# Kernel tuning notes

Measured on AMD Instinct MI355X. Metric: run time of the kernel, lower is better.

Reference implementation:

```python
"""Hybrid bidirectional encoder block: parallel gated merge of a bidirectional chunked GLA branch and a chunked
spatial-gating (gMLP) branch, adaLN-conditioned, pre-RMSNorm, plain residual, final RMSNorm.

Inputs:  x (BATCH, SEQ, D_MODEL) float32, c (BATCH, D_MODEL) float32, plus per-layer parameters stacked on a
leading DEPTH axis.
Output:  (BATCH, SEQ, D_MODEL).
"""
import jax, jax.numpy as jnp
from jax import lax

D_MODEL = 1024
BATCH = 16
SEQ = 2048
DEPTH = 1

GLA_HEADS = 4
GLA_DK = D_MODEL // 2
GLA_DV = D_MODEL
GLA_HK = GLA_DK // GLA_HEADS
GLA_HV = GLA_DV // GLA_HEADS
GLA_RANK = 16
GLA_TAU = 16.0
GLA_CHUNK = 64
LOG_DECAY_FLOOR = -1.25

GMLP_WIDTH = D_MODEL
GMLP_GROUPS = 8
GMLP_GC = GMLP_WIDTH // GMLP_GROUPS
GMLP_CHUNK = 128

EPS = 1e-6

IN_SPLITS = (GLA_DK, GLA_DK, GLA_DV, GLA_DV, GLA_RANK, GLA_RANK,
             GMLP_WIDTH, GMLP_WIDTH, GMLP_WIDTH, D_MODEL, D_MODEL)
IN_WIDTH = sum(IN_SPLITS)


def _split_cols(p, sizes):
    outs = []
    off = 0
    for s in sizes:
        outs.append(p[..., off:off + s])
        off += s
    return outs


def _rmsnorm(x, g):
    xf = x.astype(jnp.float32)
    r = lax.rsqrt(jnp.mean(xf * xf, axis=-1, keepdims=True) + EPS)
    return (xf * r).astype(x.dtype) * g


def _layernorm(x, g, b):
    xf = x.astype(jnp.float32)
    mu = jnp.mean(xf, axis=-1, keepdims=True)
    var = jnp.mean(jnp.square(xf - mu), axis=-1, keepdims=True)
    return ((xf - mu) * lax.rsqrt(var + EPS)).astype(x.dtype) * g + b


def _gla_chunked(q, k, v, log_a, strict):
    """One-direction gated linear attention, chunked form.
    q, k, log_a: (B, H, S, dk); v: (B, H, S, dv); all float32.
    Recurrence S_t = diag(a_t) S_{t-1} + k_t^T v_t, o_t = q_t S_t (strict=False),
    or o_t = q_t (S_t - k_t^T v_t) excluding the diagonal term (strict=True)."""
    B, H, S, dk = q.shape
    dv = v.shape[-1]
    C = GLA_CHUNK
    N = S // C
    q = q.reshape(B, H, N, C, dk)
    k = k.reshape(B, H, N, C, dk)
    v = v.reshape(B, H, N, C, dv)
    b = jnp.cumsum(log_a.reshape(B, H, N, C, dk), axis=3)
    b_last = b[:, :, :, -1:, :]
    q_t = q * jnp.exp(b)
    k_t = k * jnp.exp(-b)
    k_end = k * jnp.exp(b_last - b)
    mask = jnp.tril(jnp.ones((C, C), dtype=bool), k=-1 if strict else 0)
    attn = jnp.where(mask, jnp.einsum('bhntd,bhnsd->bhnts', q_t, k_t), 0.0)
    o_intra = jnp.einsum('bhnts,bhnsv->bhntv', attn, v)
    chunk_kv = jnp.einsum('bhnsd,bhnsv->bhndv', k_end, v)
    chunk_decay = jnp.exp(b_last[:, :, :, 0, :])

    def step(state, inp):
        d, kv = inp
        return d[..., None] * state + kv, state

    init = jnp.zeros((B, H, dk, dv), dtype=q.dtype)
    _, states = lax.scan(step, init, (jnp.moveaxis(chunk_decay, 2, 0), jnp.moveaxis(chunk_kv, 2, 0)))
    states = jnp.moveaxis(states, 0, 2)
    o_inter = jnp.einsum('bhntd,bhndv->bhntv', q_t, states)
    return (o_intra + o_inter).reshape(B, H, S, dv)


def _layer(x, c, norm_g, w_ada, b_ada, w_in, alpha_fw_w, alpha_fw_b, alpha_bw_w, alpha_bw_b,
           gla_norm_g, gmlp_ln_g, gmlp_ln_b, gmlp_ws, gmlp_bs, w_br_gla, w_br_gmlp, w_out):
    B, S, _ = x.shape
    mod = jax.nn.silu(c) @ w_ada + b_ada
    shift, scale, gate = jnp.split(mod, 3, axis=-1)
    h = _rmsnorm(x, norm_g) * (1.0 + scale[:, None, :]) + shift[:, None, :]

    p = h @ w_in
    (q, k, v, z_gla, ra_f, ra_b, u, vs, z_gmlp, m_gla, m_gmlp) = _split_cols(p, IN_SPLITS)

    def heads(t, hd):
        return t.reshape(B, S, GLA_HEADS, hd).transpose(0, 2, 1, 3).astype(jnp.float32)

    log_a_f = jnp.maximum(jax.nn.log_sigmoid(ra_f @ alpha_fw_w + alpha_fw_b) / GLA_TAU, LOG_DECAY_FLOOR)
    log_a_b = jnp.maximum(jax.nn.log_sigmoid(ra_b @ alpha_bw_w + alpha_bw_b) / GLA_TAU, LOG_DECAY_FLOOR)
    qh = heads(q, GLA_HK) * (GLA_HK ** -0.5)
    kh = heads(k, GLA_HK)
    vh = heads(v, GLA_HV)
    laf = heads(log_a_f, GLA_HK)
    lab = heads(log_a_b, GLA_HK)
    flip = lambda t: jnp.flip(t, axis=2)
    o_fw = _gla_chunked(qh, kh, vh, laf, strict=False)
    o_bw = flip(_gla_chunked(flip(qh), flip(kh), flip(vh), flip(lab), strict=True))
    o = o_fw + o_bw
    o = o * lax.rsqrt(jnp.mean(o * o, axis=-1, keepdims=True) + EPS) * gla_norm_g[None, :, None, :]
    o = o.transpose(0, 2, 1, 3).reshape(B, S, GLA_DV).astype(x.dtype)
    y_gla = (o * jax.nn.silu(z_gla)) @ w_br_gla

    u = jax.nn.gelu(u, approximate=False)
    vs = _layernorm(jax.nn.gelu(vs, approximate=False), gmlp_ln_g, gmlp_ln_b)
    vs = vs.reshape(B, S // GMLP_CHUNK, GMLP_CHUNK, GMLP_GROUPS, GMLP_GC)
    sg = jnp.einsum('gts,bnsgc->bntgc', gmlp_ws, vs) + gmlp_bs.T[None, None, :, :, None]
    sg = sg.reshape(B, S, GMLP_WIDTH)
    y_gmlp = (u * sg * jax.nn.silu(z_gmlp)) @ w_br_gmlp

    merged = jax.nn.sigmoid(m_gla) * y_gla + jax.nn.sigmoid(m_gmlp) * y_gmlp
    return x + gate[:, None, :] * (merged @ w_out)


def setup_inputs(seed: int = 0) -> dict:
    key = jax.random.key(seed)
    ks = jax.random.split(key, 20)
    D = D_MODEL
    nrm = lambda k, shape, s: jax.random.normal(k, shape, dtype=jnp.float32) * s
    return {
        'x': nrm(ks[0], (BATCH, SEQ, D), 1.0),
        'c': nrm(ks[1], (BATCH, D), 1.0),
        'norm_g': 1.0 + nrm(ks[2], (DEPTH, D), 0.02),
        'w_ada': nrm(ks[3], (DEPTH, D, 3 * D), 0.5 * D ** -0.5),
        'b_ada': nrm(ks[4], (DEPTH, 3 * D), 0.02),
        'w_in': nrm(ks[5], (DEPTH, D, IN_WIDTH), D ** -0.5),
        'alpha_fw_w': nrm(ks[6], (DEPTH, GLA_RANK, GLA_DK), GLA_RANK ** -0.5),
        'alpha_fw_b': nrm(ks[7], (DEPTH, GLA_DK), 0.1),
        'alpha_bw_w': nrm(ks[8], (DEPTH, GLA_RANK, GLA_DK), GLA_RANK ** -0.5),
        'alpha_bw_b': nrm(ks[9], (DEPTH, GLA_DK), 0.1),
        'gla_norm_g': 1.0 + nrm(ks[10], (DEPTH, GLA_HEADS, GLA_HV), 0.02),
        'gmlp_ln_g': 1.0 + nrm(ks[11], (DEPTH, GMLP_WIDTH), 0.02),
        'gmlp_ln_b': nrm(ks[12], (DEPTH, GMLP_WIDTH), 0.02),
        'gmlp_ws': nrm(ks[13], (DEPTH, GMLP_GROUPS, GMLP_CHUNK, GMLP_CHUNK), GMLP_CHUNK ** -0.5),
        'gmlp_bs': 1.0 + nrm(ks[14], (DEPTH, GMLP_GROUPS, GMLP_CHUNK), 0.02),
        'w_br_gla': nrm(ks[15], (DEPTH, GLA_DV, D), GLA_DV ** -0.5),
        'w_br_gmlp': nrm(ks[16], (DEPTH, GMLP_WIDTH, D), GMLP_WIDTH ** -0.5),
        'w_out': nrm(ks[17], (DEPTH, D, D), D ** -0.5),
        'final_g': 1.0 + nrm(ks[18], (D,), 0.02),
    }


def reference(x, c, norm_g, w_ada, b_ada, w_in, alpha_fw_w, alpha_fw_b, alpha_bw_w, alpha_bw_b,
              gla_norm_g, gmlp_ln_g, gmlp_ln_b, gmlp_ws, gmlp_bs, w_br_gla, w_br_gmlp, w_out, final_g):
    h = x
    for l in range(DEPTH):
        h = _layer(h, c, norm_g[l], w_ada[l], b_ada[l], w_in[l],
                   alpha_fw_w[l], alpha_fw_b[l], alpha_bw_w[l], alpha_bw_b[l],
                   gla_norm_g[l], gmlp_ln_g[l], gmlp_ln_b[l], gmlp_ws[l], gmlp_bs[l],
                   w_br_gla[l], w_br_gmlp[l], w_out[l])
    return _rmsnorm(h, final_g)
```

## Files before the change

### kernel.hip

```cpp
#include <hip/hip_runtime.h>
#include <hip/hip_cooperative_groups.h>
#include <cstdio>
#include <cstdint>
namespace cg = cooperative_groups;
namespace pg8 {
#define PG8_LAS __attribute__((address_space(3)))
typedef unsigned short bf16_t;
typedef short bf16x8 __attribute__((ext_vector_type(8)));
typedef float f32x4 __attribute__((ext_vector_type(4)));
typedef unsigned u32x4 __attribute__((ext_vector_type(4)));
constexpr int BM = 256, BK = 64, HALF = 128, HTB = HALF * BK * 2  , STAGE_BYTES = 8 * HTB, NXCD = 8, WGM = 8;

__host__ __device__ __forceinline__ int lds_byte(int r, int c) { const int st = (r >> 4) * 2 + (c >> 5), rr = r & 15, cc = c & 31, ob = rr * 64 + cc * 2; return st * 1024 + (ob ^ (((ob >> 9) & 1) << 5)); }
__host__ __device__ __forceinline__ void stage_rc(int b, int& R, int& C) { const int st = b / 1024, sb = b % 1024, swz = sb ^ (((sb >> 9) & 1) << 5); R = (st >> 1) * 16 + swz / 64; C = (st & 1) * 32 + (swz % 64) / 2; }
__host__ __device__ __forceinline__ int perm32(int rho) { const int n = rho >> 4, i = rho & 15; return 8 * (i >> 2) + 4 * n + (i & 3); }

struct Unit { int pm, pn; };
struct Gemm { const bf16_t* A; const bf16_t* Bt; int M, N, K; };

struct StaticOrder {
    int nM, nN, nwg, G, c;
    __host__ __device__ void init(int M, int N, int G_, int c_) { nM = M / BM; nN = N / BM; nwg = nM * nN; G = G_; c = c_; }
    __host__ __device__ bool next(int i, Unit& u) const {
        const long L = (long)i * G + c; if (L >= nwg) return false;
// ... 207 lines not shown
                    f32x4 v0 = acc[ai][bj][m][0] * (f32x4){bf_lo(g.x), bf_hi(g.x), bf_lo(g.y), bf_hi(g.y)}, v1 = acc[ai][bj][m][1] * (f32x4){bf_lo(g.z), bf_hi(g.z), bf_lo(g.w), bf_hi(g.w)};
                    if (!FIRST) { const u32x4 p = *(const u32x4*)(mg + off); v0 += (f32x4){bf_lo(p.x), bf_hi(p.x), bf_lo(p.y), bf_hi(p.y)}; v1 += (f32x4){bf_lo(p.z), bf_hi(p.z), bf_lo(p.w), bf_hi(p.w)}; }
                    *(u32x4*)(mg + off) = pack8(v0, v1); }
    }
};
struct EpiOut {
    static constexpr bool PERM = false, AFTER_DRAIN = false;
    const float* x; const float* gate; float* out;
    __device__ __forceinline__ void operator()(const f32x4 (&acc)[2][2][4][2], const Unit& u, int wr, int wc, int fr, int fq) const {
        const int row0 = u.pm * BM + wr * 64 + fr, c0 = u.pn * BM + wc * 32 + 4 * fq;
#pragma unroll
        for (int ai = 0; ai < 2; ++ai)
#pragma unroll
            for (int m = 0; m < 4; ++m) { const int row = row0 + ai * HALF + m * 16; const float* gp = gate + (size_t)(row >> 11) * 3072;
#pragma unroll
                for (int bj = 0; bj < 2; ++bj)
#pragma unroll
                    for (int n = 0; n < 2; ++n) { const int c = c0 + bj * HALF + 16 * n; const size_t off = (size_t)row * 1024 + c;
                        *(f32x4*)(out + off) = *(const f32x4*)(x + off) + *(const f32x4*)(gp + c) * acc[ai][bj][m][n]; } }
    }
};
}

#ifndef REP_P2
#define REP_P2 1
#endif
#ifndef REP_GLA
#define REP_GLA 1
#endif
#ifndef REP_P45
#define REP_P45 1
#endif
#ifndef PG8_SP2
#define PG8_SP2 true
#endif
#ifndef PG8_ALIGN
#define PG8_ALIGN true
#endif
#define LAS __attribute__((address_space(3)))
typedef unsigned short bf16;
typedef float f32x4 __attribute__((ext_vector_type(4)));
typedef short bf16x8 __attribute__((ext_vector_type(8)));
typedef unsigned u32x4 __attribute__((ext_vector_type(4)));
typedef unsigned u32x2 __attribute__((ext_vector_type(2)));
constexpr int NWAVES = 8, NTHR = 512;
constexpr int D = 1024, NB = 16, S = 2048, M = NB * S, NINP = 8448  , NIN_SRC = 8224;
constexpr float EPS = 1e-6f;
constexpr size_t MiB = 1u << 20;
constexpr size_t WS_MOD = 1 * MiB;
constexpr size_t WS_WIN = 2 * MiB, WS_WG = 19 * MiB, WS_WM = 21 * MiB, WS_WO = 23 * MiB;
constexpr size_t WS_RA = 26 * MiB;
constexpr size_t WS_Q = 32 * MiB, WS_K = 64 * MiB, WS_V = 96 * MiB, WS_SZ = 160 * MiB, WS_UG = 224 * MiB, WS_GV = 288 * MiB, WS_SMG = 352 * MiB, WS_SMM = 416 * MiB, WS_END = 480 * MiB;
constexpr size_t WS_MG = WS_Q;
constexpr int LDS_BYTES = 147456;

__device__ __forceinline__ unsigned pk2(float lo, float hi) { return pg8::cvt_pk_bf16(lo, hi); }
__device__ __forceinline__ float bf_lo(unsigned w) { return __uint_as_float(w << 16); }
__device__ __forceinline__ float bf_hi(unsigned w) { return __uint_as_float(w & 0xffff0000u); }
__device__ __forceinline__ float bf2f(unsigned short h) { return __uint_as_float((unsigned)h << 16); }
__device__ __forceinline__ unsigned short f2bf(float f) { return (unsigned short)(pk2(f, 0.f) & 0xffffu); }
__device__ __forceinline__ float wave_sum(float v) {
#pragma unroll
    for (int o = 1; o < 64; o <<= 1) v += __shfl_xor(v, o);
    return v;
}
#define MFMA16(a, b, c) __builtin_amdgcn_mfma_f32_16x16x32_bf16((a), (b), (c), 0, 0, 0)

__device__ __forceinline__ void p0_mod(LAS unsigned char* lds, const float* c, const float* w_ada, const float* b_ada, float* mod, int blk, int tid) {
    LAS float* sc = (LAS float*)lds;
    LAS float* red = (LAS float*)(lds + 65536);
    for (int i = tid; i < NB * D; i += NTHR) { const float v = c[i]; sc[(i & (D - 1)) * 16 + (i >> 10)] = v / (1.0f + __expf(-v)); }
    __syncthreads();
    const int wave = tid >> 6, lane = tid & 63, col = 64 * blk + lane;
    float acc[16];
#pragma unroll
    for (int b = 0; b < 16; ++b) acc[b] = 0.f;
    for (int k0 = 0; k0 < 128; k0 += 32) {
        float w[32];
#pragma unroll
        for (int j = 0; j < 32; ++j) w[j] = w_ada[(size_t)(wave * 128 + k0 + j) * 3072 + col];
#pragma unroll
        for (int j = 0; j < 32; ++j) { const LAS f32x4* sp = (const LAS f32x4*)(sc + (wave * 128 + k0 + j) * 16);
#pragma unroll
            for (int q = 0; q < 4; ++q) { const f32x4 s4 = sp[q]; acc[4 * q] += s4[0] * w[j]; acc[4 * q + 1] += s4[1] * w[j]; acc[4 * q + 2] += s4[2] * w[j]; acc[4 * q + 3] += s4[3] * w[j]; } }
    }
#pragma unroll
    for (int b = 0; b < 16; ++b) red[(wave * 16 + b) * 64 + lane] = acc[b];
    __syncthreads();
    for (int o = tid; o < 1024; o += NTHR) { const int b = o >> 6, l = o & 63; float s = b_ada[64 * blk + l];
#pragma unroll
        for (int w = 0; w < 8; ++w) s += red[(w * 16 + b) * 64 + l];
        mod[(size_t)b * 3072 + 64 * blk + l] = s; }
    __syncthreads();
}
__device__ __forceinline__ void transpose_item(const float* W, int Nsrc, bf16* WT, int K, int dst_row0, int src_col0, int k0, LAS float* scr, int lane) {
    if (src_col0 >= 0) {
        float t[32];
#pragma unroll
        for (int i = 0; i < 32; ++i) { const int kk = 2 * i + (lane >> 5); t[i] = W[(size_t)(k0 + kk) * Nsrc + src_col0 + (lane & 31)]; }
#pragma unroll
        for (int i = 0; i < 32; ++i) { const int kk = 2 * i + (lane >> 5); scr[kk * 33 + (lane & 31)] = t[i]; }
    } else {
#pragma unroll 8
        for (int i = 0; i < 32; ++i) { const int kk = 2 * i + (lane >> 5); scr[kk * 33 + (lane & 31)] = 0.f; }
    }
    asm volatile("s_waitcnt vmcnt(0) lgkmcnt(0)" ::: "memory");
    const int c = lane & 7;
#pragma unroll
    for (int j = 0; j < 4; ++j) { const int n = (lane >> 3) + 8 * j; const LAS float* s = scr + (8 * c) * 33 + n;
        u32x4 o; o.x = pk2(s[0 * 33], s[1 * 33]); o.y = pk2(s[2 * 33], s[3 * 33]); o.z = pk2(s[4 * 33], s[5 * 33]); o.w = pk2(s[6 * 33], s[7 * 33]);
        *(u32x4*)(WT + (size_t)(dst_row0 + n) * K + k0 + 8 * c) = o; }
    asm volatile("s_waitcnt lgkmcnt(0)" ::: "memory");
}
__device__ __forceinline__ int win_src_block(int db) {
    if (db < 96) return db;
    if (db < 160) { const int T = (db - 96) >> 3, r = (db - 96) & 7; return r < 4 ? 97 + 4 * T + r : 161 + 4 * T + (r - 4); }
    if (db < 192) return 129 + (db - 160);
    if (db < 224) return 193 + (db - 192);
    if (db < 256) return 225 + (db - 224);
    if (db == 256) return 96;
    return -1;
}

struct Args {
    const float* in[19]; float* out; unsigned char* ws;
};

constexpr int G_Q = 0, G_K = 17408, G_KE = 34816, G_VT = 53248, G_P = 71680, G_ST = 80896, G_RA = 115712, G_EBL = 119808, G_CS = 120320, G_END = 122368;
static_assert(G_END <= LDS_BYTES, "GLA LDS map");
__device__ __forceinline__ void gla_item(LAS unsigned char* lds, const bf16* __restrict__ qb, const bf16* __restrict__ kb, const bf16* __restrict__ vb, const float* __restrict__ rab,
                                         const float* __restrict__ aw_p, const float* __restrict__ ab_p, bf16* __restrict__ ob, int b, int h, int dir, int vh, int tid) {
    const int lane = tid & 63, wave = __builtin_amdgcn_readfirstlane(tid >> 6), l15 = lane & 15, lg = lane >> 4;
    const int d = tid & 127, tq = tid >> 7;
    float aw[16];
#pragma unroll
    for (int r = 0; r < 16; ++r) aw[r] = aw_p[r * 512 + h * 128 + d];
    const float ab = ab_p[h * 128 + d];
    f32x4 st[8];
#pragma unroll
    for (int i = 0; i < 8; ++i) st[i] = (f32x4){0.f, 0.f, 0.f, 0.f};
    for (int i = tid; i < 34816 / 16; i += NTHR) *(LAS u32x4*)(lds + G_ST + i * 16) = (u32x4){0u, 0u, 0u, 0u};
    u32x4 rq[2], rk[2], rv[2]; f32x4 rr = (f32x4){0.f, 0.f, 0.f, 0.f};
    const size_t tokb = (size_t)b * S;
#define GLA_TOK(n, r) (tokb + (size_t)(dir ? (S - 1 - (64 * (n) + (r))) : (64 * (n) + (r))))
#define GLA_LOAD(n) do { \
        _Pragma("unroll") for (int i = 0; i < 2; ++i) { const int p = tid + 512 * i, row = p >> 4, c8 = p & 15; const size_t tok = GLA_TOK(n, row); \
            rq[i] = *(const u32x4*)(qb + tok * 512 + h * 128 + c8 * 8); rk[i] = *(const u32x4*)(kb + tok * 512 + h * 128 + c8 * 8); } \
        _Pragma("unroll") for (int i = 0; i < 2; ++i) { const int s = tid & 63, c8 = (tid >> 6) + 8 * i; const size_t tok = GLA_TOK(n, s); \
            rv[i] = *(const u32x4*)(vb + tok * 1024 + h * 256 + vh * 128 + c8 * 8); } \
        if (tid < 256) { const int row = tid >> 2, part = tid & 3; rr = *(const f32x4*)(rab + GLA_TOK(n, row) * 32 + dir * 16 + part * 4); } } while (0)
    GLA_LOAD(0);
    for (int n = 0; n < 32; ++n) {
#pragma unroll
        for (int i = 0; i < 2; ++i) { const int p = tid + 512 * i, row = p >> 4, c8 = p & 15;
            *(LAS u32x4*)(lds + G_Q + row * 272 + c8 * 16) = rq[i]; *(LAS u32x4*)(lds + G_K + row * 272 + c8 * 16) = rk[i]; }
#pragma unroll
        for (int i = 0; i < 2; ++i) { const int s = tid & 63, c8 = (tid >> 6) + 8 * i; LAS unsigned short* vt = (LAS unsigned short*)(lds + G_VT + (c8 * 8) * 144 + 2 * s);
            vt[0 * 72] = (unsigned short)(rv[i].x & 0xffffu); vt[1 * 72] = (unsigned short)(rv[i].x >> 16); vt[2 * 72] = (unsigned short)(rv[i].y & 0xffffu); vt[3 * 72] = (unsigned short)(rv[i].y >> 16);
            vt[4 * 72] = (unsigned short)(rv[i].z & 0xffffu); vt[5 * 72] = (unsigned short)(rv[i].z >> 16); vt[6 * 72] = (unsigned short)(rv[i].w & 0xffffu); vt[7 * 72] = (unsigned short)(rv[i].w >> 16); }
        if (tid < 256) { const int row = tid >> 2, part = tid & 3; *(LAS f32x4*)(lds + G_RA + (row * 16 + part * 4) * 4) = rr; }
        if (n + 1 < 32) GLA_LOAD(n + 1);
        __syncthreads();
        float bl[16]; float run = 0.f;
#pragma unroll
        for (int i = 0; i < 16; ++i) { const int jj = 16 * tq + i; const LAS f32x4* rp = (const LAS f32x4*)(lds + G_RA + jj * 64);
            const f32x4 r0 = rp[0], r1 = rp[1], r2 = rp[2], r3 = rp[3];
            float z = ab;
            z += r0[0] * aw[0]; z += r0[1] * aw[1]; z += r0[2] * aw[2]; z += r0[3] * aw[3]; z += r1[0] * aw[4]; z += r1[1] * aw[5]; z += r1[2] * aw[6]; z += r1[3] * aw[7];
            z += r2[0] * aw[8]; z += r2[1] * aw[9]; z += r2[2] * aw[10]; z += r2[3] * aw[11]; z += r3[0] * aw[12]; z += r3[1] * aw[13]; z += r3[2] * aw[14]; z += r3[3] * aw[15];
            const float ls = fminf(z, 0.f) - __logf(1.0f + __expf(-fabsf(z)));
            run += fmaxf(ls * 0.0625f, -1.25f); bl[i] = run; }
        ((LAS float*)(lds + G_CS))[tq * 128 + d] = run;
        __syncthreads();
        { const LAS float* cs = (const LAS float*)(lds + G_CS); const float c0 = cs[d], c1 = cs[128 + d], c2 = cs[256 + d], c3 = cs[384 + d];
          const float prefix = (tq > 0 ? c0 : 0.f) + (tq > 1 ? c1 : 0.f) + (tq > 2 ? c2 : 0.f), blast = (c0 + c1) + (c2 + c3);
          unsigned kew[8];
#pragma unroll
          for (int i = 0; i < 16; i += 2) {
              float kef[2];
#pragma unroll
              for (int e = 0; e < 2; ++e) { const int jj = 16 * tq + i + e; const float bb = bl[i + e] + prefix;
                  LAS unsigned short* qp = (LAS unsigned short*)(lds + G_Q + jj * 272 + 2 * d); LAS unsigned short* kp = (LAS unsigned short*)(lds + G_K + jj * 272 + 2 * d);
                  const float qv = bf2f(*qp), kv = bf2f(*kp);
                  *qp = f2bf(qv * __expf(bb)); *kp = f2bf(kv * __expf(-bb)); kef[e] = kv * __expf(blast - bb); }
              kew[i >> 1] = pk2(kef[0], kef[1]); }
          *(LAS u32x4*)(lds + G_KE + d * 144 + 32 * tq) = (u32x4){kew[0], kew[1], kew[2], kew[3]};
          *(LAS u32x4*)(lds + G_KE + d * 144 + 32 * tq + 16) = (u32x4){kew[4], kew[5], kew[6], kew[7]};
          if (tq == 0) ((LAS float*)(lds + G_EBL))[d] = __expf(blast); }
        __syncthreads();
        { const int ti = wave >> 1;
#pragma unroll
          for (int u = 0; u < 2; ++u) { const int si = 2 * (wave & 1) + u; f32x4 acc = (f32x4){0.f, 0.f, 0.f, 0.f};
#pragma unroll
              for (int ks = 0; ks < 4; ++ks) { const bf16x8 a = *(const LAS bf16x8*)(lds + G_K + (16 * si + l15) * 272 + (32 * ks + 8 * lg) * 2);
                  const bf16x8 bq = *(const LAS bf16x8*)(lds + G_Q + (16 * ti + l15) * 272 + (32 * ks + 8 * lg) * 2); acc = MFMA16(a, bq, acc); }
              const int t = 16 * ti + l15, s0 = 16 * si + 4 * lg; float pv[4];
#pragma unroll
              for (int r = 0; r < 4; ++r) { const int s = s0 + r; const bool keep = dir ? (s < t) : (s <= t); pv[r] = keep ? acc[r] : 0.f; }
              *(LAS u32x2*)(lds + G_P + t * 144 + s0 * 2) = (u32x2){pk2(pv[0], pv[1]), pk2(pv[2], pv[3])}; } }
        __syncthreads();
        bf16x8 av[2], as[4];
#pragma unroll
        for (int ks = 0; ks < 2; ++ks) av[ks] = *(const LAS bf16x8*)(lds + G_VT + (16 * wave + l15) * 144 + (32 * ks + 8 * lg) * 2);
#pragma unroll
        for (int ks = 0; ks < 4; ++ks) as[ks] = *(const LAS bf16x8*)(lds + G_ST + (16 * wave + l15) * 272 + (32 * ks + 8 * lg) * 2);
#pragma unroll
        for (int tt = 0; tt < 4; ++tt) { f32x4 acc = (f32x4){0.f, 0.f, 0.f, 0.f};
#pragma unroll
            for (int ks = 0; ks < 2; ++ks) { const bf16x8 bp = *(const LAS bf16x8*)(lds + G_P + (16 * tt + l15) * 144 + (32 * ks + 8 * lg) * 2); acc = MFMA16(av[ks], bp, acc); }
#pragma unroll
            for (int ks = 0; ks < 4; ++ks) { const bf16x8 bq = *(const LAS bf16x8*)(lds + G_Q + (16 * tt + l15) * 272 + (32 * ks + 8 * lg) * 2); acc = MFMA16(as[ks], bq, acc); }
            const size_t tok = GLA_TOK(n, 16 * tt + l15);
            *(u32x2*)(ob + tok * 1024 + h * 256 + vh * 128 + 16 * wave + 4 * lg) = (u32x2){pk2(acc[0], acc[1]), pk2(acc[2], acc[3])}; }
#pragma unroll
        for (int dt = 0; dt < 8; ++dt) { const f32x4 e4 = *(const LAS f32x4*)(lds + G_EBL + (16 * dt + 4 * lg) * 4); st[dt] = st[dt] * e4;
#pragma unroll
            for (int ks = 0; ks < 2; ++ks) { const bf16x8 a = *(const LAS bf16x8*)(lds + G_KE + (16 * dt + l15) * 144 + (32 * ks + 8 * lg) * 2); st[dt] = MFMA16(a, av[ks], st[dt]); }
            *(LAS u32x2*)(lds + G_ST + (16 * wave + l15) * 272 + (16 * dt + 4 * lg) * 2) = (u32x2){pk2(st[dt][0], st[dt][1]), pk2(st[dt][2], st[dt][3])}; }
        __syncthreads();
    }
#undef GLA_LOAD
#undef GLA_TOK
}

constexpr int M_VNT = 0, M_WS = 34816, M_MU = 69632, M_RS = 70144;
__device__ __forceinline__ void gmlp_item(LAS unsigned char* lds, const bf16* __restrict__ gv, bf16* ug, const float* __restrict__ lng, const float* __restrict__ lnb,
                                          const float* __restrict__ wsp, const float* __restrict__ bsp, int item, int tid) {
    const int lane = tid & 63, wave = __builtin_amdgcn_readfirstlane(tid >> 6), l15 = lane & 15, lg = lane >> 4;
    const size_t T0 = (size_t)(item >> 4) * S + (size_t)(item & 15) * 128;
    LAS float* MU = (LAS float*)(lds + M_MU); LAS float* RS = (LAS float*)(lds + M_RS);
    for (int rr0 = 0; rr0 < 16; rr0 += 8) {
        u32x4 x0[8], x1[8];
#pragma unroll
        for (int u = 0; u < 8; ++u) { const u32x4* p = (const u32x4*)(gv + (T0 + 16 * wave + rr0 + u) * 1024); x0[u] = p[lane]; x1[u] = p[64 + lane]; }
#pragma unroll
        for (int u = 0; u < 8; ++u) { float s = 0.f, s2 = 0.f;
#define ACC2(w) do { const float a_ = bf_lo(w), b_ = bf_hi(w); s += a_ + b_; s2 += a_ * a_ + b_ * b_; } while (0)
            ACC2(x0[u].x); ACC2(x0[u].y); ACC2(x0[u].z); ACC2(x0[u].w); ACC2(x1[u].x); ACC2(x1[u].y); ACC2(x1[u].z); ACC2(x1[u].w);
#undef ACC2
            s = wave_sum(s); s2 = wave_sum(s2);
            const float mu = s * (1.0f / 1024.0f), var = fmaxf(s2 * (1.0f / 1024.0f) - mu * mu, 0.f);
            if (lane == 0) { MU[16 * wave + rr0 + u] = mu; RS[16 * wave + rr0 + u] = 1.0f / sqrtf(var + EPS); } }
    }
    u32x4 raw[4]; f32x4 w4[8];
    const int s_ = tid & 127;
#define GM_LOAD(g) do { \
        _Pragma("unroll") for (int i = 0; i < 4; ++i) { const int c8 = (tid >> 7) + 4 * i; raw[i] = *(const u32x4*)(gv + (T0 + s_) * 1024 + 128 * (g) + 8 * c8); } \
        _Pragma("unroll") for (int i = 0; i < 8; ++i) { const int p = tid + 512 * i, t = p >> 5, s4 = p & 31; w4[i] = *(const f32x4*)(wsp + ((size_t)(g) * 128 + t) * 128 + 4 * s4); } } while (0)
    GM_LOAD(0);
    __syncthreads();
    for (int g = 0; g < 8; ++g) {
        { const float mu = MU[s_], rs = RS[s_];
#pragma unroll
          for (int i = 0; i < 4; ++i) { const int c8 = (tid >> 7) + 4 * i;
              const f32x4 g0 = *(const f32x4*)(lng + 128 * g + 8 * c8), g1 = *(const f32x4*)(lng + 128 * g + 8 * c8 + 4), b0 = *(const f32x4*)(lnb + 128 * g + 8 * c8), b1 = *(const f32x4*)(lnb + 128 * g + 8 * c8 + 4);
              LAS unsigned short* vt = (LAS unsigned short*)(lds + M_VNT + (8 * c8) * 272 + 2 * s_);
              vt[0 * 136] = f2bf((bf_lo(raw[i].x) - mu) * rs * g0[0] + b0[0]); vt[1 * 136] = f2bf((bf_hi(raw[i].x) - mu) * rs * g0[1] + b0[1]);
              vt[2 * 136] = f2bf((bf_lo(raw[i].y) - mu) * rs * g0[2] + b0[2]); vt[3 * 136] = f2bf((bf_hi(raw[i].y) - mu) * rs * g0[3] + b0[3]);
              vt[4 * 136] = f2bf((bf_lo(raw[i].z) - mu) * rs * g1[0] + b1[0]); vt[5 * 136] = f2bf((bf_hi(raw[i].z) - mu) * rs * g1[1] + b1[1]);
              vt[6 * 136] = f2bf((bf_lo(raw[i].w) - mu) * rs * g1[2] + b1[2]); vt[7 * 136] = f2bf((bf_hi(raw[i].w) - mu) * rs * g1[3] + b1[3]); } }
#pragma unroll
        for (int i = 0; i < 8; ++i) { const int p = tid + 512 * i, t = p >> 5, s4 = p & 31;
            *(LAS u32x2*)(lds + M_WS + t * 272 + 8 * s4) = (u32x2){pk2(w4[i][0], w4[i][1]), pk2(w4[i][2], w4[i][3])}; }
        if (g + 1 < 8) GM_LOAD(g + 1);
        u32x2 uu[8]; float bias[8];
#pragma unroll
        for (int tt = 0; tt < 8; ++tt) { const int t = 16 * tt + l15; uu[tt] = *(const u32x2*)(ug + (T0 + t) * 1024 + 128 * g + 16 * wave + 4 * lg); bias[tt] = bsp[g * 128 + t]; }
        __syncthreads();
        bf16x8 a[4];
#pragma unroll
        for (int ks = 0; ks < 4; ++ks) a[ks] = *(const LAS bf16x8*)(lds + M_VNT + (16 * wave + l15) * 272 + (32 * ks + 8 * lg) * 2);
#pragma unroll
        for (int tt = 0; tt < 8; ++tt) { f32x4 acc = (f32x4){0.f, 0.f, 0.f, 0.f};
#pragma unroll
            for (int ks = 0; ks < 4; ++ks) { const bf16x8 bw = *(const LAS bf16x8*)(lds + M_WS + (16 * tt + l15) * 272 + (32 * ks + 8 * lg) * 2); acc = MFMA16(a[ks], bw, acc); }
            const int t = 16 * tt + l15;
            *(u32x2*)(ug + (T0 + t) * 1024 + 128 * g + 16 * wave + 4 * lg) = (u32x2){pk2((acc[0] + bias[tt]) * bf_lo(uu[tt].x), (acc[1] + bias[tt]) * bf_hi(uu[tt].x)), pk2((acc[2] + bias[tt]) * bf_lo(uu[tt].y), (acc[3] + bias[tt]) * bf_hi(uu[tt].y))}; }
        __syncthreads();
    }
#undef GM_LOAD
}

constexpr int MISC_OFF = 131072 + 320;
constexpr int CW_BAR = 4096;
constexpr size_t CTL_ZERO_BYTES = 65536;

#define XB_TMO      128
#define XB_XCNT(j)  (256  + 64 * (j))
#define XB_XSUB(j)  (1280 + 64 * (j))
#define XB_XGEN(j)  (2304 + 64 * (j))
#define XB_TOP      3328
#define XB_TOPGEN   3392
#define XCD_BAR_WORDS 3456
#define XB_SPIN_CAP (1u << 18)

__device__ __forceinline__ unsigned xb_ld(unsigned* p)              { return __hip_atomic_load(p, __ATOMIC_RELAXED, __HIP_MEMORY_SCOPE_AGENT); }
__device__ __forceinline__ unsigned xb_add(unsigned* p, unsigned v) { return __hip_atomic_fetch_add(p, v, __ATOMIC_RELAXED, __HIP_MEMORY_SCOPE_AGENT); }
__device__ __forceinline__ unsigned xb_xcc_id() { return (unsigned)__builtin_amdgcn_s_getreg((3 << 11) | 20) & 0xFu; }
#define XB_SPIN(cond, bar) do { unsigned _sp = 0; while (cond) { __builtin_amdgcn_s_sleep(1); \
    if ((++_sp & 255u) == 0u) { if (xb_ld(&(bar)[XB_TMO])) break; if (_sp > XB_SPIN_CAP) { atomicAdd(&(bar)[XB_TMO], 1u); break; } } } } while (0)

struct XcdBarrier {
    unsigned* bar; unsigned x;
    volatile LAS unsigned* st;
};

__device__ __forceinline__ XcdBarrier xcd_barrier_post(unsigned* bar, volatile LAS unsigned* st) {
    XcdBarrier b; b.bar = bar; b.x = xb_xcc_id(); b.st = st;
    if (threadIdx.x == 0) (void)xb_add(&bar[XB_XCNT(b.x)], 1u);
    return b;
}
__device__ __forceinline__ void xcd_barrier_complete(unsigned* bar, unsigned x, unsigned& nloc, unsigned& nx) {
    const unsigned G = gridDim.x * gridDim.y * gridDim.z;
    unsigned sum, cnt, mine, sp = 0u;
    for (;;) {
        sum = 0u; cnt = 0u; mine = 0u;
#pragma unroll
        for (unsigned j = 0; j < 16; ++j) { const unsigned c = xb_ld(&bar[XB_XCNT(j)]); sum += c; cnt += (c > 0u) ? 1u : 0u; mine = (j == x) ? c : mine; }
        if (sum == G) break;
        __builtin_amdgcn_s_sleep(1);
        if ((++sp & 255u) == 0u) { if (xb_ld(&bar[XB_TMO])) break; if (sp > XB_SPIN_CAP) { atomicAdd(&bar[XB_TMO], 1u); break; } }
    }
    nloc = mine > 0u ? mine : 1u; nx = cnt > 0u ? cnt : 1u;
}

__device__ __forceinline__ void xcd_barrier(const XcdBarrier& b) {
    asm volatile("s_waitcnt vmcnt(0)" ::: "memory");
    __syncthreads();
    if (threadIdx.x == 0) {
        unsigned* bar = b.bar;
        __builtin_amdgcn_s_waitcnt(0);
        unsigned nloc = b.st[0], nx = b.st[1];
        if (nloc == 0u) { xcd_barrier_complete(bar, b.x, nloc, nx); b.st[0] = nloc; b.st[1] = nx; }
        const unsigned old = xb_add(&bar[XB_XSUB(b.x)], 1u);
        const unsigned gen = old / nloc;
        if (old + 1u == (gen + 1u) * nloc) {
// ... 196 lines not shown
```

Before: 1.295 ms.

## Pipeline GLA chunk prep with wave-specialized double buffering and restage gMLP via LDS

Restructures the GLA chunk loop. Half the waves now compute the next chunk's decay cumsum and q/k scaling (using MFMA for the alpha projection plus a DPP prefix scan) while the other half run the output and state-update MFMAs on the current chunk, with Q/K double-buffered in LDS. The running state stays in registers instead of round-tripping through LDS, and output tiles are staged in LDS for coalesced stores. The gMLP item now loads the gate tensor with coalesced vector reads into LDS and uses ds_read_tr16 transposed reads for the A operand. In exchange, LDS use grows, and the alpha projection input is split into bf16 hi/lo parts, which changes numerics slightly.

```diff
diff --git a/kernel.hip b/kernel.hip
--- a/kernel.hip
+++ b/kernel.hip
@@ -283,7 +283,7 @@
 constexpr size_t WS_RA = 26 * MiB;
 constexpr size_t WS_Q = 32 * MiB, WS_K = 64 * MiB, WS_V = 96 * MiB, WS_SZ = 160 * MiB, WS_UG = 224 * MiB, WS_GV = 288 * MiB, WS_SMG = 352 * MiB, WS_SMM = 416 * MiB, WS_END = 480 * MiB;
 constexpr size_t WS_MG = WS_Q;
-constexpr int LDS_BYTES = 147456;
+constexpr int LDS_BYTES = 163840;
 
 __device__ __forceinline__ unsigned pk2(float lo, float hi) { return pg8::cvt_pk_bf16(lo, hi); }
 __device__ __forceinline__ float bf_lo(unsigned w) { return __uint_as_float(w << 16); }
@@ -357,104 +357,142 @@
     const float* in[19]; float* out; unsigned char* ws;
 };
 
-constexpr int G_Q = 0, G_K = 17408, G_KE = 34816, G_VT = 53248, G_P = 71680, G_ST = 80896, G_RA = 115712, G_EBL = 119808, G_CS = 120320, G_END = 122368;
-static_assert(G_END <= LDS_BYTES, "GLA LDS map");
+constexpr int G_Q0 = 0, G_K0 = 17408, G_QKB = 34816  , G_KT0 = 69632, G_KTB = 18432, G_VT = 106496, G_P = 124928, G_RA = 134144, G_EBL0 = 138240, G_EBLB = 512, G_OS = 139264  , G_END = 156672;
+static_assert(G_END <= LDS_BYTES - 128, "GLA LDS map");
+#define DPP_ROW_SHR(x, n) __builtin_bit_cast(float, __builtin_amdgcn_update_dpp(0, __builtin_bit_cast(int, (x)), 0x110 + (n), 0xf, 0xf, true))
+__device__ __forceinline__ void gla_A(LAS unsigned char* lds, int buf, const bf16x8 awf, const float (&abv)[4], int wave, int lane, int l15, int lg) {
+    constexpr float LOG2E = 1.4426950408889634f;
+    LAS unsigned char* Qb_ = lds + G_Q0 + buf * G_QKB; LAS unsigned char* Kb_ = lds + G_K0 + buf * G_QKB; LAS unsigned char* KTb = lds + G_KT0 + buf * G_KTB;
+    float b2[4][4];
+#pragma unroll
+    for (int tt = 0; tt < 4; ++tt) { const bf16x8 bfr = *(const LAS bf16x8*)(lds + G_RA + (16 * tt + l15) * 64 + 16 * lg);
+        const f32x4 zz = MFMA16(awf, bfr, ((f32x4){0.f, 0.f, 0.f, 0.f}));
+#pragma unroll
+        for (int r = 0; r < 4; ++r) { const float z = zz[r] + abv[r];
+            const float e = __builtin_amdgcn_exp2f(-fabsf(z) * LOG2E), l2 = __builtin_amdgcn_logf(1.0f + e);
+            float x = fmaxf((fminf(z, 0.f) * LOG2E - l2) * 0.0625f, -1.25f * LOG2E);
+            x += DPP_ROW_SHR(x, 1); x += DPP_ROW_SHR(x, 2); x += DPP_ROW_SHR(x, 4); x += DPP_ROW_SHR(x, 8);
+            b2[tt][r] = x; } }
+    float blast[4];
+#pragma unroll
+    for (int r = 0; r < 4; ++r) { const float t0 = __shfl(b2[0][r], lane | 15), t1 = __shfl(b2[1][r], lane | 15), t2 = __shfl(b2[2][r], lane | 15), t3 = __shfl(b2[3][r], lane | 15);
+        b2[1][r] += t0; b2[2][r] += t0 + t1; b2[3][r] += (t0 + t1) + t2; blast[r] = (t0 + t1) + (t2 + t3); }
+    if (l15 == 0) *(LAS f32x4*)(lds + G_EBL0 + buf * G_EBLB + (16 * wave + 4 * lg) * 4) = (f32x4){__builtin_amdgcn_exp2f(blast[0]), __builtin_amdgcn_exp2f(blast[1]), __builtin_amdgcn_exp2f(blast[2]), __builtin_amdgcn_exp2f(blast[3])};
+#pragma unroll
+    for (int tt = 0; tt < 4; ++tt) { const int t = 16 * tt + l15;
+        LAS u32x2* qp = (LAS u32x2*)(Qb_ + t * 272 + (16 * wave + 4 * lg) * 2); LAS u32x2* kp = (LAS u32x2*)(Kb_ + t * 272 + (16 * wave + 4 * lg) * 2);
+        const u32x2 q2 = *qp, k2 = *kp;
+        const float e0 = __builtin_amdgcn_exp2f(b2[tt][0]), e1 = __builtin_amdgcn_exp2f(b2[tt][1]), e2 = __builtin_amdgcn_exp2f(b2[tt][2]), e3 = __builtin_amdgcn_exp2f(b2[tt][3]);
+        const float n0 = __builtin_amdgcn_exp2f(-b2[tt][0]), n1 = __builtin_amdgcn_exp2f(-b2[tt][1]), n2 = __builtin_amdgcn_exp2f(-b2[tt][2]), n3 = __builtin_amdgcn_exp2f(-b2[tt][3]);
+        *qp = (u32x2){pk2(bf_lo(q2.x) * e0, bf_hi(q2.x) * e1), pk2(bf_lo(q2.y) * e2, bf_hi(q2.y) * e3)};
+        const unsigned kw0 = pk2(bf_lo(k2.x) * n0, bf_hi(k2.x) * n1), kw1 = pk2(bf_lo(k2.y) * n2, bf_hi(k2.y) * n3);
+        *kp = (u32x2){kw0, kw1};
+        LAS unsigned short* kt = (LAS unsigned short*)(KTb + (16 * wave + 4 * lg) * 144 + 2 * t);
+        kt[0] = (unsigned short)(kw0 & 0xffffu); kt[72] = (unsigned short)(kw0 >> 16); kt[144] = (unsigned short)(kw1 & 0xffffu); kt[216] = (unsigned short)(kw1 >> 16); }
+}
+__device__ __forceinline__ void gla_CD(LAS unsigned char* lds, int buf, f32x4 (&st)[8], int wave, int l15, int lg) {
+    const LAS unsigned char* Qb_ = lds + G_Q0 + buf * G_QKB; const LAS unsigned char* KTb = lds + G_KT0 + buf * G_KTB;
+    bf16x8 av[2], as[4];
+#pragma unroll
+    for (int ks = 0; ks < 2; ++ks) av[ks] = *(const LAS bf16x8*)(lds + G_VT + (16 * wave + l15) * 144 + (32 * ks + 8 * lg) * 2);
+#pragma unroll
+    for (int ks = 0; ks < 4; ++ks) { const u32x4 w = (u32x4){pk2(st[2 * ks][0], st[2 * ks][1]), pk2(st[2 * ks][2], st[2 * ks][3]), pk2(st[2 * ks + 1][0], st[2 * ks + 1][1]), pk2(st[2 * ks + 1][2], st[2 * ks + 1][3])};
+        as[ks] = __builtin_bit_cast(bf16x8, w); }
+#pragma unroll
+    for (int tt = 0; tt < 4; ++tt) { f32x4 acc = (f32x4){0.f, 0.f, 0.f, 0.f};
+#pragma unroll
+        for (int ks = 0; ks < 2; ++ks) { const bf16x8 bp = *(const LAS bf16x8*)(lds + G_P + (16 * tt + l15) * 144 + (32 * ks + 8 * lg) * 2); acc = MFMA16(av[ks], bp, acc); }
+#pragma unroll
+        for (int ks = 0; ks < 4; ++ks) { const LAS unsigned char* qa = Qb_ + (16 * tt + l15) * 272 + (32 * ks + 4 * lg) * 2;
+            const u32x2 lo = *(const LAS u32x2*)qa, hi = *(const LAS u32x2*)(qa + 32);
+            acc = MFMA16(as[ks], __builtin_bit_cast(bf16x8, ((u32x4){lo.x, lo.y, hi.x, hi.y})), acc); }
+        *(LAS u32x2*)(lds + G_OS + (16 * tt + l15) * 272 + (16 * wave + 4 * lg) * 2) = (u32x2){pk2(acc[0], acc[1]), pk2(acc[2], acc[3])}; }
+#pragma unroll
+    for (int dt = 0; dt < 8; ++dt) { const f32x4 e4 = *(const LAS f32x4*)(lds + G_EBL0 + buf * G_EBLB + (16 * dt + 4 * lg) * 4);
+#pragma unroll
+        for (int ks = 0; ks < 2; ++ks) { const bf16x8 a = *(const LAS bf16x8*)(KTb + (16 * dt + l15) * 144 + (32 * ks + 8 * lg) * 2); st[dt] = MFMA16(a, av[ks], st[dt]); }
+        st[dt] = st[dt] * e4; }
+}
 __device__ __forceinline__ void gla_item(LAS unsigned char* lds, const bf16* __restrict__ qb, const bf16* __restrict__ kb, const bf16* __restrict__ vb, const float* __restrict__ rab,
                                          const float* __restrict__ aw_p, const float* __restrict__ ab_p, bf16* __restrict__ ob, int b, int h, int dir, int vh, int tid) {
     const int lane = tid & 63, wave = __builtin_amdgcn_readfirstlane(tid >> 6), l15 = lane & 15, lg = lane >> 4;
-    const int d = tid & 127, tq = tid >> 7;
-    float aw[16];
-#pragma unroll
-    for (int r = 0; r < 16; ++r) aw[r] = aw_p[r * 512 + h * 128 + d];
-    const float ab = ab_p[h * 128 + d];
+    bf16x8 awf;
+#pragma unroll
+    for (int j = 0; j < 8; ++j) awf[j] = (short)f2bf(aw_p[(8 * (lg & 1) + j) * 512 + h * 128 + 16 * wave + l15]);
+    float abv[4];
+#pragma unroll
+    for (int r = 0; r < 4; ++r) abv[r] = ab_p[h * 128 + 16 * wave + 4 * lg + r];
     f32x4 st[8];
 #pragma unroll
     for (int i = 0; i < 8; ++i) st[i] = (f32x4){0.f, 0.f, 0.f, 0.f};
-    for (int i = tid; i < 34816 / 16; i += NTHR) *(LAS u32x4*)(lds + G_ST + i * 16) = (u32x4){0u, 0u, 0u, 0u};
     u32x4 rq[2], rk[2], rv[2]; f32x4 rr = (f32x4){0.f, 0.f, 0.f, 0.f};
-    const size_t tokb = (size_t)b * S;
+    const size_t tokb = (size_t)b * S; const int colbase = h * 256 + vh * 128;
 #define GLA_TOK(n, r) (tokb + (size_t)(dir ? (S - 1 - (64 * (n) + (r))) : (64 * (n) + (r))))
-#define GLA_LOAD(n) do { \
+#define GLA_LOAD_QK(n) do { \
         _Pragma("unroll") for (int i = 0; i < 2; ++i) { const int p = tid + 512 * i, row = p >> 4, c8 = p & 15; const size_t tok = GLA_TOK(n, row); \
             rq[i] = *(const u32x4*)(qb + tok * 512 + h * 128 + c8 * 8); rk[i] = *(const u32x4*)(kb + tok * 512 + h * 128 + c8 * 8); } \
+        if (tid < 256) { const int row = tid >> 2, part = tid & 3; rr = *(const f32x4*)(rab + GLA_TOK(n, row) * 32 + dir * 16 + part * 4); } } while (0)
+#define GLA_LOAD_V(n) do { \
         _Pragma("unroll") for (int i = 0; i < 2; ++i) { const int s = tid & 63, c8 = (tid >> 6) + 8 * i; const size_t tok = GLA_TOK(n, s); \
-            rv[i] = *(const u32x4*)(vb + tok * 1024 + h * 256 + vh * 128 + c8 * 8); } \
-        if (tid < 256) { const int row = tid >> 2, part = tid & 3; rr = *(const f32x4*)(rab + GLA_TOK(n, row) * 32 + dir * 16 + part * 4); } } while (0)
-    GLA_LOAD(0);
+            rv[i] = *(const u32x4*)(vb + tok * 1024 + colbase + c8 * 8); } } while (0)
+#define GLA_STORE_QK(buf) do { \
+        _Pragma("unroll") for (int i = 0; i < 2; ++i) { const int p = tid + 512 * i, row = p >> 4, c8 = p & 15; \
+            *(LAS u32x4*)(lds + G_Q0 + (buf) * G_QKB + row * 272 + c8 * 16) = rq[i]; *(LAS u32x4*)(lds + G_K0 + (buf) * G_QKB + row * 272 + c8 * 16) = rk[i]; } \
+        if (tid < 256) { const int row = tid >> 2, part = tid & 3; \
+            const unsigned h0 = pk2(rr[0], rr[1]), h1 = pk2(rr[2], rr[3]); \
+            const unsigned l0 = pk2(rr[0] - bf_lo(h0), rr[1] - bf_hi(h0)), l1 = pk2(rr[2] - bf_lo(h1), rr[3] - bf_hi(h1)); \
+            *(LAS u32x2*)(lds + G_RA + row * 64 + part * 8) = (u32x2){h0, h1}; *(LAS u32x2*)(lds + G_RA + row * 64 + 32 + part * 8) = (u32x2){l0, l1}; } } while (0)
+#define GLA_STORE_V() do { \
+        _Pragma("unroll") for (int i = 0; i < 2; ++i) { const int s = tid & 63, c8 = (tid >> 6) + 8 * i; LAS unsigned short* vt = (LAS unsigned short*)(lds + G_VT + (c8 * 8) * 144 + 2 * s); \
+            vt[0 * 72] = (unsigned short)(rv[i].x & 0xffffu); vt[1 * 72] = (unsigned short)(rv[i].x >> 16); vt[2 * 72] = (unsigned short)(rv[i].y & 0xffffu); vt[3 * 72] = (unsigned short)(rv[i].y >> 16); \
+            vt[4 * 72] = (unsigned short)(rv[i].z & 0xffffu); vt[5 * 72] = (unsigned short)(rv[i].z >> 16); vt[6 * 72] = (unsigned short)(rv[i].w & 0xffffu); vt[7 * 72] = (unsigned short)(rv[i].w >> 16); } } while (0)
+#define GLA_STORE_O(n) do { \
+        _Pragma("unroll") for (int i = 0; i < 2; ++i) { const int p = tid + 512 * i, row = p >> 4, c8 = p & 15; \
+            *(u32x4*)(ob + GLA_TOK(n, row) * 1024 + colbase + c8 * 8) = *(const LAS u32x4*)(lds + G_OS + row * 272 + c8 * 16); } } while (0)
+    GLA_LOAD_QK(0); GLA_LOAD_V(0);
+    GLA_STORE_QK(0); GLA_STORE_V();
+    GLA_LOAD_QK(1);
+    __syncthreads();
+    gla_A(lds, 0, awf, abv, wave, lane, l15, lg);
+    __syncthreads();
     for (int n = 0; n < 32; ++n) {
-#pragma unroll
-        for (int i = 0; i < 2; ++i) { const int p = tid + 512 * i, row = p >> 4, c8 = p & 15;
-            *(LAS u32x4*)(lds + G_Q + row * 272 + c8 * 16) = rq[i]; *(LAS u32x4*)(lds + G_K + row * 272 + c8 * 16) = rk[i]; }
-#pragma unroll
-        for (int i = 0; i < 2; ++i) { const int s = tid & 63, c8 = (tid >> 6) + 8 * i; LAS unsigned short* vt = (LAS unsigned short*)(lds + G_VT + (c8 * 8) * 144 + 2 * s);
-            vt[0 * 72] = (unsigned short)(rv[i].x & 0xffffu); vt[1 * 72] = (unsigned short)(rv[i].x >> 16); vt[2 * 72] = (unsigned short)(rv[i].y & 0xffffu); vt[3 * 72] = (unsigned short)(rv[i].y >> 16);
-            vt[4 * 72] = (unsigned short)(rv[i].z & 0xffffu); vt[5 * 72] = (unsigned short)(rv[i].z >> 16); vt[6 * 72] = (unsigned short)(rv[i].w & 0xffffu); vt[7 * 72] = (unsigned short)(rv[i].w >> 16); }
-        if (tid < 256) { const int row = tid >> 2, part = tid & 3; *(LAS f32x4*)(lds + G_RA + (row * 16 + part * 4) * 4) = rr; }
-        if (n + 1 < 32) GLA_LOAD(n + 1);
-        __syncthreads();
-        float bl[16]; float run = 0.f;
-#pragma unroll
-        for (int i = 0; i < 16; ++i) { const int jj = 16 * tq + i; const LAS f32x4* rp = (const LAS f32x4*)(lds + G_RA + jj * 64);
-            const f32x4 r0 = rp[0], r1 = rp[1], r2 = rp[2], r3 = rp[3];
-            float z = ab;
-            z += r0[0] * aw[0]; z += r0[1] * aw[1]; z += r0[2] * aw[2]; z += r0[3] * aw[3]; z += r1[0] * aw[4]; z += r1[1] * aw[5]; z += r1[2] * aw[6]; z += r1[3] * aw[7];
-            z += r2[0] * aw[8]; z += r2[1] * aw[9]; z += r2[2] * aw[10]; z += r2[3] * aw[11]; z += r3[0] * aw[12]; z += r3[1] * aw[13]; z += r3[2] * aw[14]; z += r3[3] * aw[15];
-            const float ls = fminf(z, 0.f) - __logf(1.0f + __expf(-fabsf(z)));
-            run += fmaxf(ls * 0.0625f, -1.25f); bl[i] = run; }
-        ((LAS float*)(lds + G_CS))[tq * 128 + d] = run;
-        __syncthreads();
-        { const LAS float* cs = (const LAS float*)(lds + G_CS); const float c0 = cs[d], c1 = cs[128 + d], c2 = cs[256 + d], c3 = cs[384 + d];
-          const float prefix = (tq > 0 ? c0 : 0.f) + (tq > 1 ? c1 : 0.f) + (tq > 2 ? c2 : 0.f), blast = (c0 + c1) + (c2 + c3);
-          unsigned kew[8];
-#pragma unroll
-          for (int i = 0; i < 16; i += 2) {
-              float kef[2];
-#pragma unroll
-              for (int e = 0; e < 2; ++e) { const int jj = 16 * tq + i + e; const float bb = bl[i + e] + prefix;
-                  LAS unsigned short* qp = (LAS unsigned short*)(lds + G_Q + jj * 272 + 2 * d); LAS unsigned short* kp = (LAS unsigned short*)(lds + G_K + jj * 272 + 2 * d);
-                  const float qv = bf2f(*qp), kv = bf2f(*kp);
-                  *qp = f2bf(qv * __expf(bb)); *kp = f2bf(kv * __expf(-bb)); kef[e] = kv * __expf(blast - bb); }
-              kew[i >> 1] = pk2(kef[0], kef[1]); }
-          *(LAS u32x4*)(lds + G_KE + d * 144 + 32 * tq) = (u32x4){kew[0], kew[1], kew[2], kew[3]};
-          *(LAS u32x4*)(lds + G_KE + d * 144 + 32 * tq + 16) = (u32x4){kew[4], kew[5], kew[6], kew[7]};
-          if (tq == 0) ((LAS float*)(lds + G_EBL))[d] = __expf(blast); }
-        __syncthreads();
+        const int buf = n & 1;
         { const int ti = wave >> 1;
 #pragma unroll
           for (int u = 0; u < 2; ++u) { const int si = 2 * (wave & 1) + u; f32x4 acc = (f32x4){0.f, 0.f, 0.f, 0.f};
 #pragma unroll
-              for (int ks = 0; ks < 4; ++ks) { const bf16x8 a = *(const LAS bf16x8*)(lds + G_K + (16 * si + l15) * 272 + (32 * ks + 8 * lg) * 2);
-                  const bf16x8 bq = *(const LAS bf16x8*)(lds + G_Q + (16 * ti + l15) * 272 + (32 * ks + 8 * lg) * 2); acc = MFMA16(a, bq, acc); }
+              for (int ks = 0; ks < 4; ++ks) { const bf16x8 a = *(const LAS bf16x8*)(lds + G_K0 + buf * G_QKB + (16 * si + l15) * 272 + (32 * ks + 8 * lg) * 2);
+                  const bf16x8 bq = *(const LAS bf16x8*)(lds + G_Q0 + buf * G_QKB + (16 * ti + l15) * 272 + (32 * ks + 8 * lg) * 2); acc = MFMA16(a, bq, acc); }
               const int t = 16 * ti + l15, s0 = 16 * si + 4 * lg; float pv[4];
 #pragma unroll
               for (int r = 0; r < 4; ++r) { const int s = s0 + r; const bool keep = dir ? (s < t) : (s <= t); pv[r] = keep ? acc[r] : 0.f; }
               *(LAS u32x2*)(lds + G_P + t * 144 + s0 * 2) = (u32x2){pk2(pv[0], pv[1]), pk2(pv[2], pv[3])}; } }
+        if (n > 0) GLA_STORE_O(n - 1);
+        if (n + 1 < 32) GLA_STORE_QK(buf ^ 1);
+        if (n > 0) GLA_STORE_V();
         __syncthreads();
-        bf16x8 av[2], as[4];
-#pragma unroll
-        for (int ks = 0; ks < 2; ++ks) av[ks] = *(const LAS bf16x8*)(lds + G_VT + (16 * wave + l15) * 144 + (32 * ks + 8 * lg) * 2);
-#pragma unroll
-        for (int ks = 0; ks < 4; ++ks) as[ks] = *(const LAS bf16x8*)(lds + G_ST + (16 * wave + l15) * 272 + (32 * ks + 8 * lg) * 2);
-#pragma unroll
-        for (int tt = 0; tt < 4; ++tt) { f32x4 acc = (f32x4){0.f, 0.f, 0.f, 0.f};
-#pragma unroll
-            for (int ks = 0; ks < 2; ++ks) { const bf16x8 bp = *(const LAS bf16x8*)(lds + G_P + (16 * tt + l15) * 144 + (32 * ks + 8 * lg) * 2); acc = MFMA16(av[ks], bp, acc); }
-#pragma unroll
-            for (int ks = 0; ks < 4; ++ks) { const bf16x8 bq = *(const LAS bf16x8*)(lds + G_Q + (16 * tt + l15) * 272 + (32 * ks + 8 * lg) * 2); acc = MFMA16(as[ks], bq, acc); }
-            const size_t tok = GLA_TOK(n, 16 * tt + l15);
-            *(u32x2*)(ob + tok * 1024 + h * 256 + vh * 128 + 16 * wave + 4 * lg) = (u32x2){pk2(acc[0], acc[1]), pk2(acc[2], acc[3])}; }
-#pragma unroll
-        for (int dt = 0; dt < 8; ++dt) { const f32x4 e4 = *(const LAS f32x4*)(lds + G_EBL + (16 * dt + 4 * lg) * 4); st[dt] = st[dt] * e4;
-#pragma unroll
-            for (int ks = 0; ks < 2; ++ks) { const bf16x8 a = *(const LAS bf16x8*)(lds + G_KE + (16 * dt + l15) * 144 + (32 * ks + 8 * lg) * 2); st[dt] = MFMA16(a, av[ks], st[dt]); }
-            *(LAS u32x2*)(lds + G_ST + (16 * wave + l15) * 272 + (16 * dt + 4 * lg) * 2) = (u32x2){pk2(st[dt][0], st[dt][1]), pk2(st[dt][2], st[dt][3])}; }
+        if (n + 2 < 32) GLA_LOAD_QK(n + 2);
+        if (n + 1 < 32) GLA_LOAD_V(n + 1);
+#pragma unroll 1
+        for (int ph = 0; ph < 2; ++ph) {
+            if ((ph == 0) == (wave < 4)) { if (n + 1 < 32) gla_A(lds, buf ^ 1, awf, abv, wave, lane, l15, lg); }
+            else gla_CD(lds, buf, st, wave, l15, lg);
+        }
         __syncthreads();
     }
-#undef GLA_LOAD
+    GLA_STORE_O(31);
+    __syncthreads();
+#undef GLA_STORE_O
+#undef GLA_LOAD_QK
+#undef GLA_LOAD_V
+#undef GLA_STORE_QK
+#undef GLA_STORE_V
 #undef GLA_TOK
 }
 
-constexpr int M_VNT = 0, M_WS = 34816, M_MU = 69632, M_RS = 70144;
+constexpr int M_VN = 0, M_WS = 34816, M_U = 69632, M_MU = 104448, M_RS = 104960;
+typedef short v4i16_t __attribute__((ext_vector_type(4)));
+__device__ __forceinline__ u32x2 lds_tr16(const LAS unsigned char* p) { return __builtin_bit_cast(u32x2, __builtin_amdgcn_ds_read_tr16_b64_v4i16((LAS v4i16_t*)p)); }
 __device__ __forceinline__ void gmlp_item(LAS unsigned char* lds, const bf16* __restrict__ gv, bf16* ug, const float* __restrict__ lng, const float* __restrict__ lnb,
                                           const float* __restrict__ wsp, const float* __restrict__ bsp, int item, int tid) {
     const int lane = tid & 63, wave = __builtin_amdgcn_readfirstlane(tid >> 6), l15 = lane & 15, lg = lane >> 4;
@@ -473,46 +511,48 @@
             const float mu = s * (1.0f / 1024.0f), var = fmaxf(s2 * (1.0f / 1024.0f) - mu * mu, 0.f);
             if (lane == 0) { MU[16 * wave + rr0 + u] = mu; RS[16 * wave + rr0 + u] = 1.0f / sqrtf(var + EPS); } }
     }
-    u32x4 raw[4]; f32x4 w4[8];
-    const int s_ = tid & 127;
+    const int c8 = tid & 15, rb = tid >> 4;
+    u32x4 raw[4], uraw[4]; f32x4 w4[8];
 #define GM_LOAD(g) do { \
-        _Pragma("unroll") for (int i = 0; i < 4; ++i) { const int c8 = (tid >> 7) + 4 * i; raw[i] = *(const u32x4*)(gv + (T0 + s_) * 1024 + 128 * (g) + 8 * c8); } \
+        _Pragma("unroll") for (int i = 0; i < 4; ++i) { const size_t off = (T0 + rb + 32 * i) * 1024 + 128 * (g) + 8 * c8; raw[i] = *(const u32x4*)(gv + off); uraw[i] = *(const u32x4*)(ug + off); } \
         _Pragma("unroll") for (int i = 0; i < 8; ++i) { const int p = tid + 512 * i, t = p >> 5, s4 = p & 31; w4[i] = *(const f32x4*)(wsp + ((size_t)(g) * 128 + t) * 128 + 4 * s4); } } while (0)
     GM_LOAD(0);
     __syncthreads();
     for (int g = 0; g < 8; ++g) {
-        { const float mu = MU[s_], rs = RS[s_];
-#pragma unroll
-          for (int i = 0; i < 4; ++i) { const int c8 = (tid >> 7) + 4 * i;
-              const f32x4 g0 = *(const f32x4*)(lng + 128 * g + 8 * c8), g1 = *(const f32x4*)(lng + 128 * g + 8 * c8 + 4), b0 = *(const f32x4*)(lnb + 128 * g + 8 * c8), b1 = *(const f32x4*)(lnb + 128 * g + 8 * c8 + 4);
-              LAS unsigned short* vt = (LAS unsigned short*)(lds + M_VNT + (8 * c8) * 272 + 2 * s_);
-              vt[0 * 136] = f2bf((bf_lo(raw[i].x) - mu) * rs * g0[0] + b0[0]); vt[1 * 136] = f2bf((bf_hi(raw[i].x) - mu) * rs * g0[1] + b0[1]);
-              vt[2 * 136] = f2bf((bf_lo(raw[i].y) - mu) * rs * g0[2] + b0[2]); vt[3 * 136] = f2bf((bf_hi(raw[i].y) - mu) * rs * g0[3] + b0[3]);
-              vt[4 * 136] = f2bf((bf_lo(raw[i].z) - mu) * rs * g1[0] + b1[0]); vt[5 * 136] = f2bf((bf_hi(raw[i].z) - mu) * rs * g1[1] + b1[1]);
-              vt[6 * 136] = f2bf((bf_lo(raw[i].w) - mu) * rs * g1[2] + b1[2]); vt[7 * 136] = f2bf((bf_hi(raw[i].w) - mu) * rs * g1[3] + b1[3]); } }
+        { const f32x4 g0 = *(const f32x4*)(lng + 128 * g + 8 * c8), g1 = *(const f32x4*)(lng + 128 * g + 8 * c8 + 4), b0 = *(const f32x4*)(lnb + 128 * g + 8 * c8), b1 = *(const f32x4*)(lnb + 128 * g + 8 * c8 + 4);
+#pragma unroll
+          for (int i = 0; i < 4; ++i) { const int s_ = rb + 32 * i; const float mu = MU[s_], rs = RS[s_];
+              const f32x4 v0 = ((f32x4){bf_lo(raw[i].x), bf_hi(raw[i].x), bf_lo(raw[i].y), bf_hi(raw[i].y)} - mu) * rs * g0 + b0;
+              const f32x4 v1 = ((f32x4){bf_lo(raw[i].z), bf_hi(raw[i].z), bf_lo(raw[i].w), bf_hi(raw[i].w)} - mu) * rs * g1 + b1;
+              *(LAS u32x4*)(lds + M_VN + s_ * 272 + c8 * 16) = (u32x4){pk2(v0[0], v0[1]), pk2(v0[2], v0[3]), pk2(v1[0], v1[1]), pk2(v1[2], v1[3])};
+              *(LAS u32x4*)(lds + M_U + s_ * 272 + c8 * 16) = uraw[i]; } }
 #pragma unroll
         for (int i = 0; i < 8; ++i) { const int p = tid + 512 * i, t = p >> 5, s4 = p & 31;
             *(LAS u32x2*)(lds + M_WS + t * 272 + 8 * s4) = (u32x2){pk2(w4[i][0], w4[i][1]), pk2(w4[i][2], w4[i][3])}; }
         if (g + 1 < 8) GM_LOAD(g + 1);
-        u32x2 uu[8]; float bias[8];
-#pragma unroll
-        for (int tt = 0; tt < 8; ++tt) { const int t = 16 * tt + l15; uu[tt] = *(const u32x2*)(ug + (T0 + t) * 1024 + 128 * g + 16 * wave + 4 * lg); bias[tt] = bsp[g * 128 + t]; }
+        float bias[8];
+#pragma unroll
+        for (int tt = 0; tt < 8; ++tt) bias[tt] = bsp[g * 128 + 16 * tt + l15];
         __syncthreads();
         bf16x8 a[4];
 #pragma unroll
-        for (int ks = 0; ks < 4; ++ks) a[ks] = *(const LAS bf16x8*)(lds + M_VNT + (16 * wave + l15) * 272 + (32 * ks + 8 * lg) * 2);
+        for (int ks = 0; ks < 4; ++ks) { const LAS unsigned char* ap = lds + M_VN + (32 * ks + 8 * lg + (l15 >> 2)) * 272 + (16 * wave + 4 * (l15 & 3)) * 2;
+            const u32x2 lo = lds_tr16(ap), hi = lds_tr16(ap + 4 * 272); a[ks] = __builtin_bit_cast(bf16x8, ((u32x4){lo.x, lo.y, hi.x, hi.y})); }
 #pragma unroll
         for (int tt = 0; tt < 8; ++tt) { f32x4 acc = (f32x4){0.f, 0.f, 0.f, 0.f};
 #pragma unroll
             for (int ks = 0; ks < 4; ++ks) { const bf16x8 bw = *(const LAS bf16x8*)(lds + M_WS + (16 * tt + l15) * 272 + (32 * ks + 8 * lg) * 2); acc = MFMA16(a[ks], bw, acc); }
-            const int t = 16 * tt + l15;
-            *(u32x2*)(ug + (T0 + t) * 1024 + 128 * g + 16 * wave + 4 * lg) = (u32x2){pk2((acc[0] + bias[tt]) * bf_lo(uu[tt].x), (acc[1] + bias[tt]) * bf_hi(uu[tt].x)), pk2((acc[2] + bias[tt]) * bf_lo(uu[tt].y), (acc[3] + bias[tt]) * bf_hi(uu[tt].y))}; }
+            LAS u32x2* up = (LAS u32x2*)(lds + M_U + (16 * tt + l15) * 272 + (16 * wave + 4 * lg) * 2); const u32x2 uu = *up;
+            *up = (u32x2){pk2((acc[0] + bias[tt]) * bf_lo(uu.x), (acc[1] + bias[tt]) * bf_hi(uu.x)), pk2((acc[2] + bias[tt]) * bf_lo(uu.y), (acc[3] + bias[tt]) * bf_hi(uu.y))}; }
         __syncthreads();
-    }
+#pragma unroll
+        for (int i = 0; i < 4; ++i) { const int s_ = rb + 32 * i; *(u32x4*)(ug + (T0 + s_) * 1024 + 128 * g + 8 * c8) = *(const LAS u32x4*)(lds + M_U + s_ * 272 + c8 * 16); }
+    }
+    __syncthreads();
 #undef GM_LOAD
 }
 
-constexpr int MISC_OFF = 131072 + 320;
+constexpr int MISC_OFF = LDS_BYTES - 128;
 constexpr int CW_BAR = 4096;
 constexpr size_t CTL_ZERO_BYTES = 65536;
 
```

Result: faster. 1.207 ms (-6.7%).
